# Optimization experiments

Hardware: AMD Instinct MI355X
Metric: run time of the kernel (lower is better)

## Reference

```python
import jax, jax.numpy as jnp
from jax import lax
import numpy as np

D_MODEL = 1024
BATCH = 8
SEQ = 8192
DEPTH = 2

GRID_W = 64
CTX_LEN = 256
N_BRANCH = 3
GLA_HEADS = 4
GLA_DK = 64
GLA_DV = 128
GLA_GATE_RANK = 16
GLA_GATE_NORM = 16.0
GLA_CHUNK = 64
MLA_HEADS = 8
MLA_Q_LORA = 256
MLA_KV_LORA = 128
MLA_NOPE = 64
MLA_ROPE = 32
MLA_DV = 64
ROPE_THETA = 10000.0
ROPE_FREQS = MLA_ROPE // 4
Q_BLOCK = 128
SC_W = 512
D_FF = 2816
NORM_EPS = 1e-6
IN_SIZES = (GLA_HEADS * GLA_DK, GLA_HEADS * GLA_DK, GLA_HEADS * GLA_DV, GLA_HEADS * GLA_DV,
            2 * GLA_GATE_RANK, MLA_Q_LORA, MLA_KV_LORA, MLA_ROPE, SC_W, SC_W, SC_W,
            N_BRANCH * D_MODEL)
IN_W = sum(IN_SIZES)


def rms_norm(x, g):
    xf = x.astype(jnp.float32)
    y = xf * lax.rsqrt(jnp.mean(xf * xf, axis=-1, keepdims=True) + NORM_EPS)
    return (y * g).astype(x.dtype)


def modulate(h, shift, scale):
    return h * (1.0 + scale) + shift


def flip(t):
    return jnp.flip(t, axis=1)


def split_proj(p):
    idx = np.cumsum(IN_SIZES)[:-1].tolist()
    return jnp.split(p, idx, axis=-1)


def dwconv3(u, w):
    L = u.shape[1]
    up = jnp.pad(u, ((0, 0), (1, 1), (0, 0)))
    return up[:, 0:L] * w[0] + up[:, 1:L + 1] * w[1] + up[:, 2:L + 2] * w[2]


def axial_rope(rows):
    row = jnp.repeat(jnp.arange(rows, dtype=jnp.float32), GRID_W)
    col = jnp.tile(jnp.arange(GRID_W, dtype=jnp.float32), rows)
    inv = ROPE_THETA ** (-jnp.arange(ROPE_FREQS, dtype=jnp.float32) / ROPE_FREQS)
    ang = jnp.stack([row[:, None] * inv, col[:, None] * inv], axis=1)
    return jnp.cos(ang), jnp.sin(ang)


def apply_rope(x, cos, sin):
    xr = x.reshape(x.shape[:-1] + (2, 2, ROPE_FREQS)).astype(jnp.float32)
    x0, x1 = xr[..., 0, :], xr[..., 1, :]
    out = jnp.stack([x0 * cos - x1 * sin, x1 * cos + x0 * sin], axis=-2)
    return out.reshape(x.shape).astype(x.dtype)


def gla_heads(t, dh):
    return t.reshape(t.shape[0], t.shape[1], GLA_HEADS, dh)


def gla_log_decay(lr, w2, b2):
    z = (lr @ w2 + b2).astype(jnp.float32)
    return gla_heads(jax.nn.log_sigmoid(z) / GLA_GATE_NORM, GLA_DK)


def gla_chunked(q, k, v, log_a, s0):
    B, L, H, DK = q.shape
    DV = v.shape[-1]
    nc = L // GLA_CHUNK
    to_chunks = lambda t: t.reshape(B, nc, GLA_CHUNK, H, t.shape[-1])
    qc, kc, vc = to_chunks(q), to_chunks(k), to_chunks(v)
    b = jnp.cumsum(to_chunks(log_a).astype(jnp.float32), axis=2)
    b_last = b[:, :, -1:]
    q_in = qc * jnp.exp(b)
    k_in = kc * jnp.exp(-b)
    k_st = kc * jnp.exp(b_last - b)
    lower = jnp.tril(jnp.ones((GLA_CHUNK, GLA_CHUNK), dtype=bool))
    a_intra = jnp.where(lower, jnp.einsum('bnihd,bnjhd->bnhij', q_in, k_in), 0.0)
    o_intra = jnp.einsum('bnhij,bnjhv->bnihv', a_intra, vc)
    u = jnp.einsum('bnjhd,bnjhv->bnhdv', k_st, vc)
    decay = jnp.exp(b_last[:, :, 0])

    def step(s, xs):
        q_n, d_n, u_n = xs
        o_n = jnp.einsum('bihd,bhdv->bihv', q_n, s)
        return d_n[..., None] * s + u_n, o_n

    s_fin, o_inter = lax.scan(step, s0.astype(jnp.float32),
                              (q_in.swapaxes(0, 1), decay.swapaxes(0, 1), u.swapaxes(0, 1)))
    o = o_intra + o_inter.swapaxes(0, 1)
    return o.reshape(B, L, H, DV).astype(v.dtype), s_fin


def gla_final_state(k, v, log_a):
    b = jnp.cumsum(log_a.astype(jnp.float32), axis=1)
    return jnp.einsum('blhd,blhv->bhdv', k * jnp.exp(b[:, -1:] - b), v)


def gla_branch(q_a, k_a, v_a, r_a, alr, lp, s_f0, s_b0):
    B, L = q_a.shape[:2]
    q = gla_heads(q_a, GLA_DK) * GLA_DK ** -0.5
    k = gla_heads(k_a, GLA_DK)
    v = gla_heads(v_a, GLA_DV)
    lr_f, lr_b = jnp.split(alr, 2, axis=-1)
    la_f = gla_log_decay(lr_f, lp['w_gk2'][0], lp['b_gk2'][0])
    la_b = gla_log_decay(lr_b, lp['w_gk2'][1], lp['b_gk2'][1])
    o_f, _ = gla_chunked(q, k, v, la_f, s_f0)
    o_b, _ = gla_chunked(flip(q), flip(k), flip(v), flip(la_b), s_b0)
    o = rms_norm(o_f + flip(o_b), lp['gla_norm_g'].reshape(GLA_HEADS, GLA_DV))
    return (o.reshape(B, L, GLA_HEADS * GLA_DV) * jax.nn.silu(r_a)) @ lp['w_br_a']


def mla_q(cq, lp, rope):
    B, L = cq.shape[:2]
    q = (rms_norm(cq, lp['mla_q_norm_g']) @ lp['w_uq']).reshape(B, L, MLA_HEADS, MLA_NOPE + MLA_ROPE)
    if rope is not None:
        q_rope = apply_rope(q[..., MLA_NOPE:], rope[0][:, None], rope[1][:, None])
        q = jnp.concatenate([q[..., :MLA_NOPE], q_rope], axis=-1)
    return q * (MLA_NOPE + MLA_ROPE) ** -0.5


def mla_kv(ckv, kr, lp, rope):
    B, L = ckv.shape[:2]
    kv = (rms_norm(ckv, lp['mla_kv_norm_g']) @ lp['w_ukv']).reshape(B, L, MLA_HEADS, MLA_NOPE + MLA_DV)
    k_nope, v = kv[..., :MLA_NOPE], kv[..., MLA_NOPE:]
    if rope is not None:
        kr = apply_rope(kr, rope[0], rope[1])
    k_rope = jnp.broadcast_to(kr[:, :, None, :], (B, L, MLA_HEADS, MLA_ROPE))
    return jnp.concatenate([k_nope, k_rope], axis=-1), v


def softmax_attend(q, k, v):
    s = jnp.einsum('bqhd,bkhd->bhqk', q, k).astype(jnp.float32)
    p = jax.nn.softmax(s, axis=-1).astype(v.dtype)
    return jnp.einsum('bhqk,bkhv->bqhv', p, v)


def blocked_attend(q, k, v):
    B, L, H, Dq = q.shape
    qb = q.reshape(B, L // Q_BLOCK, Q_BLOCK, H, Dq).swapaxes(0, 1)
    o = lax.map(lambda qq: softmax_attend(qq, k, v), qb)
    return o.swapaxes(0, 1).reshape(B, L, H, v.shape[-1])


def short_conv_branch(sb, sc, sx, lp):
    return (sb * dwconv3(sc * sx, lp['sc_w'])) @ lp['w_br_c']


def merge_branches(y_a, y_b, y_c, gates, lp):
    g_a, g_b, g_c = jnp.split(jax.nn.sigmoid(gates), N_BRANCH, axis=-1)
    return (g_a * y_a + g_b * y_b + g_c * y_c) @ lp['w_o']


def context_memory(proj_c, lp):
    _, k_a, v_a, _, alr, _, ckv, kr, _, _, _, _ = split_proj(proj_c)
    k = gla_heads(k_a, GLA_DK)
    v = gla_heads(v_a, GLA_DV)
    lr_f, lr_b = jnp.split(alr, 2, axis=-1)
    s_f = gla_final_state(k, v, gla_log_decay(lr_f, lp['w_gk2'][0], lp['b_gk2'][0]))
    s_b = gla_final_state(flip(k), flip(v), flip(gla_log_decay(lr_b, lp['w_gk2'][1], lp['b_gk2'][1])))
    k_m, v_m = mla_kv(ckv, kr, lp, None)
    return (k_m, v_m, s_f, s_b)


def latent_mixers(proj, lp, rope, mem):
    k_ctx, v_ctx, s_f, s_b = mem
    q_a, k_a, v_a, r_a, alr, cq, ckv, kr, sb, sc, sx, gates = split_proj(proj)
    y_a = gla_branch(q_a, k_a, v_a, r_a, alr, lp, s_f, s_b)
    q = mla_q(cq, lp, rope)
    k, v = mla_kv(ckv, kr, lp, rope)
    o = blocked_attend(q, jnp.concatenate([k, k_ctx], axis=1), jnp.concatenate([v, v_ctx], axis=1))
    y_b = o.reshape(o.shape[0], o.shape[1], MLA_HEADS * MLA_DV) @ lp['w_br_b']
    y_c = short_conv_branch(sb, sc, sx, lp)
    return merge_branches(y_a, y_b, y_c, gates, lp)


def context_mixers(proj_c, lp, mem):
    k_ctx, v_ctx, _, _ = mem
    q_a, k_a, v_a, r_a, alr, cq, _, _, sb, sc, sx, gates = split_proj(proj_c)
    zero = jnp.zeros((proj_c.shape[0], GLA_HEADS, GLA_DK, GLA_DV), jnp.float32)
    y_a = gla_branch(q_a, k_a, v_a, r_a, alr, lp, zero, zero)
    o = softmax_attend(mla_q(cq, lp, None), k_ctx, v_ctx)
    y_b = o.reshape(o.shape[0], o.shape[1], MLA_HEADS * MLA_DV) @ lp['w_br_b']
    y_c = short_conv_branch(sb, sc, sx, lp)
    return merge_branches(y_a, y_b, y_c, gates, lp)


def conv_ffn(h, lp):
    g = dwconv3(h @ lp['w_ffn_gate'], lp['ffn_conv_w']) + lp['ffn_conv_b']
    return (jax.nn.silu(g) * (h @ lp['w_ffn_up'])) @ lp['w_ffn_down']


def setup_inputs(seed: int = 0) -> dict:
    key = jax.random.key(seed)
    ks = iter(jax.random.split(key, 32))

    def nrm(shape, scale):
        return jax.random.normal(next(ks), shape, jnp.float32) * scale

    def gain(shape):
        return 1.0 + nrm(shape, 0.05)

    L = DEPTH
    D = D_MODEL
    return {
        'x': nrm((BATCH, SEQ, D), 1.0),
        'c': nrm((BATCH, D), 1.0),
        'ctx': nrm((BATCH, CTX_LEN, D), 1.0),
        'c_ctx': nrm((D,), 1.0),
        'w_ada': nrm((L, D, 6 * D), 0.5 * D ** -0.5),
        'b_ada': nrm((L, 6 * D), 0.02),
        'norm1_g': gain((L, D)),
        'w_in': nrm((L, D, IN_W), D ** -0.5),
        'w_gk2': nrm((L, 2, GLA_GATE_RANK, GLA_HEADS * GLA_DK), GLA_GATE_RANK ** -0.5),
        'b_gk2': nrm((L, 2, GLA_HEADS * GLA_DK), 0.1),
        'gla_norm_g': gain((L, GLA_HEADS * GLA_DV)),
        'mla_q_norm_g': gain((L, MLA_Q_LORA)),
        'w_uq': nrm((L, MLA_Q_LORA, MLA_HEADS * (MLA_NOPE + MLA_ROPE)), MLA_Q_LORA ** -0.5),
        'mla_kv_norm_g': gain((L, MLA_KV_LORA)),
        'w_ukv': nrm((L, MLA_KV_LORA, MLA_HEADS * (MLA_NOPE + MLA_DV)), MLA_KV_LORA ** -0.5),
        'sc_w': nrm((L, 3, SC_W), 3 ** -0.5),
        'w_br_a': nrm((L, GLA_HEADS * GLA_DV, D), (GLA_HEADS * GLA_DV) ** -0.5),
        'w_br_b': nrm((L, MLA_HEADS * MLA_DV, D), (MLA_HEADS * MLA_DV) ** -0.5),
        'w_br_c': nrm((L, SC_W, D), SC_W ** -0.5),
        'w_o': nrm((L, D, D), D ** -0.5),
        'norm2_g': gain((L, D)),
        'w_ffn_gate': nrm((L, D, D_FF), D ** -0.5),
        'w_ffn_up': nrm((L, D, D_FF), D ** -0.5),
        'ffn_conv_w': nrm((L, 3, D_FF), 3 ** -0.5),
        'ffn_conv_b': nrm((L, D_FF), 0.02),
        'w_ffn_down': nrm((L, D_FF, D), D_FF ** -0.5),
        'final_norm_g': gain((D,)),
    }


def reference(x, c, ctx, c_ctx, w_ada, b_ada, norm1_g, w_in, w_gk2, b_gk2, gla_norm_g,
              mla_q_norm_g, w_uq, mla_kv_norm_g, w_ukv, sc_w, w_br_a, w_br_b, w_br_c, w_o,
              norm2_g, w_ffn_gate, w_ffn_up, ffn_conv_w, ffn_conv_b, w_ffn_down, final_norm_g):
    rows = x.shape[1] // GRID_W
    rope = axial_rope(rows)
    xc = ctx
    for l in range(DEPTH):
        last = l == DEPTH - 1
        lp = {
            'w_gk2': w_gk2[l], 'b_gk2': b_gk2[l], 'gla_norm_g': gla_norm_g[l],
            'mla_q_norm_g': mla_q_norm_g[l], 'w_uq': w_uq[l],
            'mla_kv_norm_g': mla_kv_norm_g[l], 'w_ukv': w_ukv[l], 'sc_w': sc_w[l],
            'w_br_a': w_br_a[l], 'w_br_b': w_br_b[l], 'w_br_c': w_br_c[l], 'w_o': w_o[l],
            'w_ffn_gate': w_ffn_gate[l], 'w_ffn_up': w_ffn_up[l], 'ffn_conv_w': ffn_conv_w[l],
            'ffn_conv_b': ffn_conv_b[l], 'w_ffn_down': w_ffn_down[l],
        }
        mod = jax.nn.silu(c) @ w_ada[l] + b_ada[l]
        mod_c = jax.nn.silu(c_ctx) @ w_ada[l] + b_ada[l]
        sh1, sc1, g1, sh2, sc2, g2 = jnp.split(mod[:, None, :], 6, axis=-1)
# ... rest of the reference not shown
```

## Files before the change

### kernel.hip

```cpp
#include <hip/hip_runtime.h>
#include <hip/hip_cooperative_groups.h>
#include <cstdio>
#include <cstdint>
namespace cg = cooperative_groups;

typedef unsigned short u16;
typedef __attribute__((ext_vector_type(8))) short bf16x8;
typedef __attribute__((ext_vector_type(4))) float f32x4;
typedef __attribute__((ext_vector_type(16))) float f32x16;

#ifndef SINGLE_LAUNCH
#define SINGLE_LAUNCH 1
#endif

constexpr int DM = 1024, SEQ = 8192, CTXL = 256, NBATCH = 8, INW = 6592, INWP = 6656, DFF = 2816;
constexpr int C_QA = 0, C_KA = 256, C_VA = 512, C_RA = 1024, C_ALR = 1536, C_CQ = 1568, C_CKV = 1824,
              C_KR = 1952, C_SB = 1984, C_SC = 2496, C_SX = 3008, C_GATE = 3520;
constexpr int NKEY = SEQ + CTXL;
constexpr int NCHUNK = NKEY / 64;
constexpr float EPS = 1e-6f;
constexpr int LDS_BYTES = 65536 + 256;
constexpr int SLOT_OFF = 65536;
constexpr int NPH_PER = 11;
constexpr int NBG = 4;
// ... 9 lines not shown
constexpr size_t W_BRC = W_BRB + 1024 * 512;
constexpr size_t W_O = W_BRC + 1024 * 512;
constexpr size_t W_GU = W_O + 1024 * 1024;
constexpr size_t W_DN = W_GU + (size_t)5632 * 1024;
constexpr size_t W_LAYER = W_DN + (size_t)1024 * 2816;

struct KArgs {
  const float* in[27];
  float* out;
  char* ws;
};
struct Params {
  const float* in[27];
  float* out;
  float* xc;
  u16* wt;
  float* mod;
  float* rope;
  int* ctr;
  float* rstdq;
  float* rstdkv;
  float* dec;
  u16* proj;
  u16* h;
  u16* m;
  u16* q;
  u16* kf;
  u16* vt;
  u16* uc;
  u16* gq;
  u16* ss;
};
constexpr size_t al256(size_t v) { return (v + 255) & ~(size_t)255; }
constexpr size_t O_CTR = 0;
constexpr size_t O_MOD = al256(O_CTR + 4096);
constexpr size_t O_ROPE = al256(O_MOD + (size_t)2 * 9 * 6144 * 4);
constexpr size_t O_XC = al256(O_ROPE + 1024 * 2 * 4);
constexpr size_t O_RSQ = al256(O_XC + (size_t)NBATCH * CTXL * DM * 4);
constexpr size_t O_RSKV = al256(O_RSQ + (size_t)RG * 4);
constexpr size_t O_DEC = al256(O_RSKV + (size_t)RG * 4);
constexpr size_t O_WT = al256(O_DEC + (size_t)NBG * NCHUNK * 4 * 2 * 64 * 4);
constexpr size_t O_PROJ = al256(O_WT + 2 * W_LAYER * 2);
constexpr size_t O_H = al256(O_PROJ + (size_t)RG * INW * 2);
constexpr size_t O_M = O_H + (size_t)RG * DM * 2;
constexpr size_t O_Q = al256(O_M + (size_t)RG * DM * 2);
constexpr size_t O_KF = al256(O_Q + (size_t)RG * 768 * 2);
constexpr size_t O_VT = al256(O_KF + (size_t)NBG * 8 * NKEY * 96 * 2);
constexpr size_t O_UC = al256(O_VT + (size_t)NBG * 8 * 64 * NKEY * 2);
constexpr size_t O_GQ = al256(O_UC + (size_t)RG * 512 * 2);
constexpr size_t O_SS = al256(O_GQ + (size_t)RG * 1024 * 2);
constexpr size_t WS_END = al256(O_SS + (size_t)NBG * NCHUNK * 4 * 2 * 8192 * 2);
static_assert(WS_END <= ((size_t)1 << 30), "workspace layout must fit 1 GiB");

extern __shared__ __attribute__((aligned(16))) char smem[];

typedef __bf16 hbf2 __attribute__((ext_vector_type(2)));
typedef float hf2 __attribute__((ext_vector_type(2)));
__device__ __forceinline__ unsigned pack2(float a, float b) {
  hf2 v = {a, b};
  return __builtin_bit_cast(unsigned, __builtin_convertvector(v, hbf2));
}
__device__ __forceinline__ u16 f2bf(float f) { return (u16)(pack2(f, 0.f) & 0xffffu); }
__device__ __forceinline__ float bf2f(u16 h) { return __uint_as_float(((unsigned)h) << 16); }
__device__ __forceinline__ float bflo(unsigned u) { return __uint_as_float(u << 16); }
__device__ __forceinline__ float bfhi(unsigned u) { return __uint_as_float(u & 0xffff0000u); }
__device__ __forceinline__ float silu_f(float x) { return x / (1.f + __expf(-x)); }
__device__ __forceinline__ float sigmoid_f(float x) { return 1.f / (1.f + __expf(-x)); }

// ... 261 lines not shown
        a4 += sc[4096 + k] * w; a5 += sc[5120 + k] * w; a6 += sc[6144 + k] * w; a7 += sc[7168 + k] * w;
        a8 += sc[8192 + k] * w;
      }
      float* rr = red + kg * 288 + cn;
      rr[0] = a0; rr[32] = a1; rr[64] = a2; rr[96] = a3; rr[128] = a4; rr[160] = a5; rr[192] = a6; rr[224] = a7; rr[256] = a8;
      __syncthreads();
      for (int e = tid; e < 288; e += 256) {
        float s = 0.f;
#pragma unroll
        for (int g8 = 0; g8 < 8; ++g8) s += red[g8 * 288 + e];
        const int v = e >> 5, n = cg_ * 32 + (e & 31);
        p.mod[((size_t)l * 9 + v) * 6144 + n] = s + p.in[5][l * 6144 + n];
      }
    } else {
      for (int e = tid; e < 1024; e += 256) {
        const int pos = e >> 3, f = e & 7;
        const float inv = (f == 0) ? 1.0f : (f == 1) ? 0.31622776601683794f : (f == 2) ? 0.1f : (f == 3) ? 0.031622776601683794f
                        : (f == 4) ? 0.01f : (f == 5) ? 0.0031622776601683794f : (f == 6) ? 0.001f : 0.00031622776601683794f;
        const float ang = (float)pos * inv;
        double s, c; sincos_d((double)ang, s, c);
        p.rope[e * 2] = (float)c; p.rope[e * 2 + 1] = (float)s;
      }
    }
  });
}

__device__ void phase_norm(const Params& p, int l, int g, int which, int* ctr) {
  const int nitems = RG / 16;
  const float* gam = (which == 0 ? p.in[6] : p.in[20]) + l * DM;
  const int shoff = which == 0 ? 0 : 3072, scoff = which == 0 ? 1024 : 4096;
  const int from_input = (which == 0 && l == 0);
  for (int it = blockIdx.x; it < nitems; it += gridDim.x) {
    const int lane = TIDX & 63, wid = TIDX >> 6;
    for (int rr = 0; rr < 4; ++rr) {
      const int r = it * 16 + wid * 4 + rr;
      const float* xr = xsrc_row_ptr(p, g, r, from_input);
      const float* mrow = p.mod + ((size_t)l * 9 + mod_index(p, g, r)) * 6144;
      float4 v[4]; float ss = 0.f;
#pragma unroll
      for (int i = 0; i < 4; ++i) {
        v[i] = *(const float4*)(xr + lane * 4 + i * 256);
        ss += v[i].x * v[i].x + v[i].y * v[i].y + v[i].z * v[i].z + v[i].w * v[i].w;
      }
      ss = wave_sum(ss);
      const float rstd = rsqrtf(ss * (1.f / 1024.f) + EPS);
#pragma unroll
      for (int i = 0; i < 4; ++i) {
        const int c = lane * 4 + i * 256;
        const float4 gg = *(const float4*)(gam + c);
        const float4 sh = *(const float4*)(mrow + shoff + c);
        const float4 sc = *(const float4*)(mrow + scoff + c);
        uint2 o;
        o.x = pack2(v[i].x * rstd * gg.x * (1.f + sc.x) + sh.x, v[i].y * rstd * gg.y * (1.f + sc.y) + sh.y);
        o.y = pack2(v[i].z * rstd * gg.z * (1.f + sc.z) + sh.z, v[i].w * rstd * gg.w * (1.f + sc.w) + sh.w);
        *(uint2*)(p.h + (size_t)r * DM + c) = o;
      }
    }
  }
}

__device__ void phase_proj(const Params& p, int l, int* ctr) {
  const int MT = RG / 128, NT = INWP / 128;
  const u16* W = p.wt + (size_t)l * W_LAYER + W_IN;
  run_q8(ctr, GEMM_CNT(MT, NT), [&](int q_, int j_) {
    int mt, nt; tile_order(j_, mlo(q_ + 1, MT) - mlo(q_, MT), NT, mt, nt); mt += mlo(q_, MT);
    f32x4 acc[4][4];
    gemm_core<4>(p.h + (size_t)mt * 128 * DM, DM, W + (size_t)nt * 128 * DM, DM, DM, acc);
    EPI_VARS
    uint2 o[4][4];
#pragma unroll
    for (int wi = 0; wi < 4; ++wi)
#pragma unroll
      for (int xi = 0; xi < 4; ++xi) {
        o[wi][xi].x = pack2(acc[wi][xi][0], acc[wi][xi][1]); o[wi][xi].y = pack2(acc[wi][xi][2], acc[wi][xi][3]);
      }
    if (nt * 128 + wc_ * 64 < INW)
      store_tile_bf16<4>(o, p.proj + (size_t)(mt * 128 + wr_ * 64) * INW + nt * 128 + wc_ * 64, INW);
  });
}

__device__ void postproj_rows(const Params& p, int l, int it) {
  const int lane = TIDX & 63, wid = TIDX >> 6;
  const float* scw = p.in[15] + (size_t)l * 3 * 512;
  for (int rr = 0; rr < 4; ++rr) {
    const int r = it * 16 + wid * 4 + rr;
    int bl, pos, isctx; rowinfo(r, NBG, bl, pos, isctx);
    const u16* pr = p.proj + (size_t)r * INW;
    {
      const uint2 u = *(const uint2*)(pr + C_CQ + lane * 4);
      const float a = bflo(u.x), b = bfhi(u.x), c = bflo(u.y), d = bfhi(u.y);
      float ss = wave_sum(a * a + b * b + c * c + d * d);
      if (lane == 0) p.rstdq[r] = rsqrtf(ss * (1.f / 256.f) + EPS);
    }
    {
      const unsigned u = *(const unsigned*)(pr + C_CKV + lane * 2);
      const float a = bflo(u), b = bfhi(u);
      float ss = wave_sum(a * a + b * b);
      if (lane == 0) p.rstdkv[r] = rsqrtf(ss * (1.f / 128.f) + EPS);
    }
    {
      const int idx = lane & 31;
      const float val = bf2f(pr[C_KR + idx]);
      const float partner = __shfl_xor(val, 8);
      float o = val;
      if (!isctx) {
        const int axis = idx >> 4, half = (idx >> 3) & 1, f = idx & 7;
        const int pa = axis ? (pos & 63) : (pos >> 6);
        const float c = p.rope[(pa * 8 + f) * 2], s = p.rope[(pa * 8 + f) * 2 + 1];
        o = half ? (val * c + partner * s) : (val * c - partner * s);
      }
      const int j = isctx ? SEQ + pos : pos;
      const u16 ob = f2bf(o);
      if (lane < 32) {
#pragma unroll
        for (int hd = 0; hd < 8; ++hd)
          p.kf[((size_t)(bl * 8 + hd) * NKEY + j) * 96 + 64 + idx] = ob;
      }
    }
    {
      const int L = isctx ? CTXL : SEQ;
      const int c0 = lane * 8;
      const uint4 sb = *(const uint4*)(pr + C_SB + c0);
      const uint4 sc1 = *(const uint4*)(pr + C_SC + c0);
      const uint4 sx1 = *(const uint4*)(pr + C_SX + c0);
      uint4 sc0 = make_uint4(0, 0, 0, 0), sx0 = sc0, sc2 = sc0, sx2 = sc0;
      if (pos > 0) { sc0 = *(const uint4*)(pr - INW + C_SC + c0); sx0 = *(const uint4*)(pr - INW + C_SX + c0); }
      if (pos < L - 1) { sc2 = *(const uint4*)(pr + INW + C_SC + c0); sx2 = *(const uint4*)(pr + INW + C_SX + c0); }
      const float4 w0a = *(const float4*)(scw + c0), w0b = *(const float4*)(scw + c0 + 4);
      const float4 w1a = *(const float4*)(scw + 512 + c0), w1b = *(const float4*)(scw + 512 + c0 + 4);
      const float4 w2a = *(const float4*)(scw + 1024 + c0), w2b = *(const float4*)(scw + 1024 + c0 + 4);
      uint4 o;
#define UC2(SBW, A0, X0, A1, X1, A2, X2, W0L, W0H, W1L, W1H, W2L, W2H) \
      pack2(bflo(SBW) * (W0L * bflo(A0) * bflo(X0) + W1L * bflo(A1) * bflo(X1) + W2L * bflo(A2) * bflo(X2)), \
            bfhi(SBW) * (W0H * bfhi(A0) * bfhi(X0) + W1H * bfhi(A1) * bfhi(X1) + W2H * bfhi(A2) * bfhi(X2)))
      o.x = UC2(sb.x, sc0.x, sx0.x, sc1.x, sx1.x, sc2.x, sx2.x, w0a.x, w0a.y, w1a.x, w1a.y, w2a.x, w2a.y);
      o.y = UC2(sb.y, sc0.y, sx0.y, sc1.y, sx1.y, sc2.y, sx2.y, w0a.z, w0a.w, w1a.z, w1a.w, w2a.z, w2a.w);
      o.z = UC2(sb.z, sc0.z, sx0.z, sc1.z, sx1.z, sc2.z, sx2.z, w0b.x, w0b.y, w1b.x, w1b.y, w2b.x, w2b.y);
      o.w = UC2(sb.w, sc0.w, sx0.w, sc1.w, sx1.w, sc2.w, sx2.w, w0b.z, w0b.w, w1b.z, w1b.w, w2b.z, w2b.w);
#undef UC2
      *(uint4*)(p.uc + (size_t)r * 512 + c0) = o;
    }
  }
}

__device__ __forceinline__ float logsig16(float z) {
  return (fminf(z, 0.f) - log1pf(__expf(-fabsf(z)))) * (1.f / 16.f);
}

__device__ void gla_prep(const Params& p, int l, int it) {
  const int tid = TIDX, lane = tid & 63, wid = tid >> 6;
  const int bl = it / (NCHUNK * 4), rem = it % (NCHUNK * 4), cidx = rem >> 2, h = rem & 3;
  const int r0 = chunk_row(bl, cidx, NBG);
  float* lr = (float*)smem;
  float* tot = (float*)(smem + 8192);
  u16* vT = (u16*)(smem + 10752);
  u16* kTf = (u16*)(smem + 29184);
  u16* kTb = (u16*)(smem + 38400);
  {
    const int t = tid >> 2, c8 = (tid & 3) * 8;
    const uint4 u = *(const uint4*)(p.proj + (size_t)(r0 + t) * INW + C_ALR + c8);
// ... 88 lines not shown
      for (int e = 0; e < 16; ++e) acc[e] = 0.f;
#pragma unroll
      for (int s = 0; s < 4; ++s) {
        const bf16x8 a = *(const bf16x8*)(vT + (32 * wid + l31) * 72 + 16 * s + 8 * hh);
        const bf16x8 b = *(const bf16x8*)(kT + (32 * dkt + l31) * 72 + 16 * s + 8 * hh);
        acc = __builtin_amdgcn_mfma_f32_32x32x16_bf16(a, b, acc, 0, 0, 0);
      }
      float* up = U + (cb + dir) * 8192;
#pragma unroll
      for (int e = 0; e < 16; ++e) {
        const int dv = 32 * wid + (e & 3) + 8 * (e >> 2) + 4 * hh;
        up[dv * 64 + 32 * dkt + l31] = acc[e];
      }
    }
  }
}

__device__ void phase_postproj(const Params& p, int l, int* ctr) {
  const int n_prep = NBG * NCHUNK * 4, n_rows = RG / 16;
  run_q8(ctr, QA_CNT(n_prep + n_rows), [&](int q_, int j_) {
    const int it = QA_ID(q_, j_);
    if (it < n_prep) gla_prep(p, l, it);
    else postproj_rows(p, l, it - n_prep);
  });
}

__device__ void gla_scan(const Params& p, int it) {
  const int tid = TIDX;
  const int sl = it & 7, dir = (it >> 3) & 1, h = (it >> 4) & 3, bl = it >> 6;
  const int e0 = sl * 1024 + tid * 4;
  const int dk = e0 & 63;
  const float* U = (const float*)p.h;
  f32x4 S = {0.f, 0.f, 0.f, 0.f};
#pragma unroll 4
  for (int step = 0; step < NCHUNK; ++step) {
    const int cidx = dir ? (NCHUNK - 1 - step) : (step < 4 ? 128 + step : step - 4);
    const size_t base = ((size_t)(bl * NCHUNK + cidx) * 4 + h) * 2 + dir;
    const f32x4 u4 = *(const f32x4*)(U + base * 8192 + e0);
    const f32x4 d4 = *(const f32x4*)(p.dec + base * 64 + dk);
    uint2 o; o.x = pack2(S[0], S[1]); o.y = pack2(S[2], S[3]);
    *(uint2*)(p.ss + base * 8192 + e0) = o;
    S = d4 * S + u4;
  }
}

__device__ void q_tile(const Params& p, int l, int t) {
  const int MT = RG / 128;
  const int nt = t / MT, mt = t % MT;
  f32x4 acc[4][4];
  gemm_core<4>(p.proj + (size_t)mt * 128 * INW + C_CQ, INW, p.wt + (size_t)l * W_LAYER + W_UQ + (size_t)nt * 128 * 256, 256, 256, acc);
  EPI_VARS
  const float QS = 0.10206207261596577f * 1.4426950408889634f;
  int bl, pos0, isctx; rowinfo(mt * 128, NBG, bl, pos0, isctx);
  float rsq[4];
  uint2 qo[4][4];
#pragma unroll
  for (int xi = 0; xi < 4; ++xi) rsq[xi] = p.rstdq[mt * 128 + EPI_TR(xi)] * QS;
#pragma unroll
  for (int xi = 0; xi < 4; ++xi) {
    const int tr = EPI_TR(xi), r = mt * 128 + tr, pos = pos0 + tr;
    const float rs = rsq[xi];
#pragma unroll
    for (int wi = 0; wi < 4; ++wi) {
      const int n16 = (nt * 128 + wc_ * 64 + wi * 16) >> 4;
      const int m6 = n16 % 6;
      float v0 = acc[wi][xi][0] * rs, v1 = acc[wi][xi][1] * rs, v2 = acc[wi][xi][2] * rs, v3 = acc[wi][xi][3] * rs;
      if (m6 >= 4 && !isctx) {
        const float p0 = __shfl_xor(v0, 32), p1 = __shfl_xor(v1, 32), p2 = __shfl_xor(v2, 32), p3 = __shfl_xor(v3, 32);
        const int pa = (m6 == 5) ? (pos & 63) : (pos >> 6);
        const int f0 = (fq_ & 1) * 4;
        const float* rp = p.rope + (pa * 8 + f0) * 2;
        const float4 cs01 = *(const float4*)rp, cs23 = *(const float4*)(rp + 4);
        const float sg = (fq_ >= 2) ? 1.f : -1.f;
        v0 = v0 * cs01.x + sg * p0 * cs01.y;
        v1 = v1 * cs01.z + sg * p1 * cs01.w;
// ... 360 lines not shown
      for (int wi = 0; wi < 4; ++wi) xv[wi] = *(const float4*)(xs + nt * 128 + EPI_NN(wi));
#pragma unroll
      for (int wi = 0; wi < 4; ++wi) {
        float4 o;
        o.x = xv[wi].x + gv[wi].x * acc[wi][xi][0]; o.y = xv[wi].y + gv[wi].y * acc[wi][xi][1];
        o.z = xv[wi].z + gv[wi].z * acc[wi][xi][2]; o.w = xv[wi].w + gv[wi].w * acc[wi][xi][3];
        *(float4*)(xd + nt * 128 + EPI_NN(wi)) = o;
      }
    }
  });
}

__device__ void phase_gu(const Params& p, int l, int* ctr) {
  const int MT = RG / 128, NT = 44;
  const u16* W = p.wt + (size_t)l * W_LAYER + W_GU;
  run_q8(ctr, GEMM_CNT(MT, NT), [&](int q_, int j_) {
    int mt, nt; tile_order(j_, mlo(q_ + 1, MT) - mlo(q_, MT), NT, mt, nt); mt += mlo(q_, MT);
    f32x4 acc[4][4];
    gemm_core<4>(p.h + (size_t)mt * 128 * DM, DM, W + (size_t)nt * 128 * DM, DM, DM, acc);
    EPI_VARS
    u16* dst = p.proj + (nt >= 22 ? (size_t)RG * DFF : 0);
    const int nb = (nt >= 22 ? nt - 22 : nt) * 128;
    uint2 o[4][4];
#pragma unroll
    for (int wi = 0; wi < 4; ++wi)
#pragma unroll
      for (int xi = 0; xi < 4; ++xi) {
        o[wi][xi].x = pack2(acc[wi][xi][0], acc[wi][xi][1]); o[wi][xi].y = pack2(acc[wi][xi][2], acc[wi][xi][3]);
      }
    store_tile_bf16<4>(o, dst + (size_t)(mt * 128 + wr_ * 64) * DFF + nb + wc_ * 64, DFF);
  });
}

__device__ void phase_act(const Params& p, int l, int* ctr) {
  const int nitems = RG / 8;
  const float* cw = p.in[23] + (size_t)l * 3 * DFF;
  const float* cb = p.in[24] + (size_t)l * DFF;
  const u16* G = p.proj;
  u16* UP = p.proj + (size_t)RG * DFF;
  for (int it = blockIdx.x; it < nitems; it += gridDim.x) {
    for (int e = TIDX; e < 8 * 352; e += 256) {
      const int rr = e / 352, c0 = (e % 352) * 8;
      const int r = it * 8 + rr;
      int bl, pos, isctx; rowinfo(r, NBG, bl, pos, isctx);
      const int L = isctx ? CTXL : SEQ;
      const u16* gp = G + (size_t)r * DFF + c0;
      const uint4 g1 = *(const uint4*)gp;
      uint4 g0 = make_uint4(0, 0, 0, 0), g2 = g0;
      if (pos > 0) g0 = *(const uint4*)(gp - DFF);
      if (pos < L - 1) g2 = *(const uint4*)(gp + DFF);
      const uint4 uu = *(const uint4*)(UP + (size_t)r * DFF + c0);
      const float4 w0a = *(const float4*)(cw + c0), w0b = *(const float4*)(cw + c0 + 4);
      const float4 w1a = *(const float4*)(cw + DFF + c0), w1b = *(const float4*)(cw + DFF + c0 + 4);
      const float4 w2a = *(const float4*)(cw + 2 * DFF + c0), w2b = *(const float4*)(cw + 2 * DFF + c0 + 4);
      const float4 ba = *(const float4*)(cb + c0), bb = *(const float4*)(cb + c0 + 4);
      uint4 o;
#define ACT2(G0, G1, G2, UU, W0L, W0H, W1L, W1H, W2L, W2H, BL, BH) \
      pack2(silu_f(W0L * bflo(G0) + W1L * bflo(G1) + W2L * bflo(G2) + BL) * bflo(UU), \
            silu_f(W0H * bfhi(G0) + W1H * bfhi(G1) + W2H * bfhi(G2) + BH) * bfhi(UU))
      o.x = ACT2(g0.x, g1.x, g2.x, uu.x, w0a.x, w0a.y, w1a.x, w1a.y, w2a.x, w2a.y, ba.x, ba.y);
      o.y = ACT2(g0.y, g1.y, g2.y, uu.y, w0a.z, w0a.w, w1a.z, w1a.w, w2a.z, w2a.w, ba.z, ba.w);
      o.z = ACT2(g0.z, g1.z, g2.z, uu.z, w0b.x, w0b.y, w1b.x, w1b.y, w2b.x, w2b.y, bb.x, bb.y);
      o.w = ACT2(g0.w, g1.w, g2.w, uu.w, w0b.z, w0b.w, w1b.z, w1b.w, w2b.z, w2b.w, bb.z, bb.w);
#undef ACT2
      *(uint4*)(UP + (size_t)r * DFF + c0) = o;
    }
  }
}

__device__ void phase_final(const Params& p, int* ctr) {
  const int nitems = NBATCH * SEQ / 16;
  const float* gam = p.in[26];
  for (int it = blockIdx.x; it < nitems; it += gridDim.x) {
    const int lane = TIDX & 63, wid = TIDX >> 6;
    for (int rr = 0; rr < 4; ++rr) {
      float* xr = p.out + ((size_t)it * 16 + wid * 4 + rr) * DM;
      float4 v[4]; float ss = 0.f;
#pragma unroll
      for (int i = 0; i < 4; ++i) {
        v[i] = *(const float4*)(xr + lane * 4 + i * 256);
        ss += v[i].x * v[i].x + v[i].y * v[i].y + v[i].z * v[i].z + v[i].w * v[i].w;
      }
      ss = wave_sum(ss);
      const float rstd = rsqrtf(ss * (1.f / 1024.f) + EPS);
#pragma unroll
      for (int i = 0; i < 4; ++i) {
        const int c = lane * 4 + i * 256;
        const float4 gg = *(const float4*)(gam + c);
        float4 o; o.x = v[i].x * rstd * gg.x; o.y = v[i].y * rstd * gg.y; o.z = v[i].z * rstd * gg.z; o.w = v[i].w * rstd * gg.w;
        *(float4*)(xr + c) = o;
      }
    }
  }
}

__device__ void run_phase(const Params& p, int ph, int* ctr) {
  if (ph == 0) { phase0(p, ctr); return; }
  if (ph == NPHASES - 1) { phase_final(p, ctr); return; }
  const int idx = ph - 1, lg = idx / NPH_PER, sub = idx % NPH_PER;
  const int l = lg / NGRP, g = lg % NGRP;
  switch (sub) {
    case 0: phase_norm(p, l, g, 0, ctr); break;
    case 1: phase_proj(p, l, ctr); break;
    case 2: phase_postproj(p, l, ctr); break;
    case 3: phase_qkv(p, l, ctr); break;
    case 4: phase_attn(p, l, ctr); break;
    case 5: phase_merge(p, l, ctr); break;
    case 6: phase_resid(p, l, g, 0, ctr); break;
    case 7: phase_norm(p, l, g, 1, ctr); break;
    case 8: phase_gu(p, l, ctr); break;
    case 9: phase_act(p, l, ctr); break;
    default: phase_resid(p, l, g, 1, ctr); break;
  }
}

__global__ void __launch_bounds__(256, 2) mega_kernel(KArgs ka, int ph_lo, int ph_hi, int coop) {
  Params p;
#pragma unroll
  for (int i = 0; i < 27; ++i) p.in[i] = ka.in[i];
  p.out = ka.out;
  char* ws = ka.ws;
  p.ctr = (int*)(ws + O_CTR); p.mod = (float*)(ws + O_MOD); p.rope = (float*)(ws + O_ROPE); p.xc = (float*)(ws + O_XC);
  p.rstdq = (float*)(ws + O_RSQ); p.rstdkv = (float*)(ws + O_RSKV); p.dec = (float*)(ws + O_DEC); p.wt = (u16*)(ws + O_WT);
  p.proj = (u16*)(ws + O_PROJ); p.h = (u16*)(ws + O_H); p.m = (u16*)(ws + O_M); p.q = (u16*)(ws + O_Q);
  p.kf = (u16*)(ws + O_KF); p.vt = (u16*)(ws + O_VT); p.uc = (u16*)(ws + O_UC); p.gq = (u16*)(ws + O_GQ);
  p.ss = (u16*)(ws + O_SS);
  for (int ph = ph_lo; ph < ph_hi; ++ph) {
#ifdef PROBE_MASK
    const int nrep = (ph > 0 && ph < NPHASES - 1 && ((PROBE_MASK >> ((ph - 1) % NPH_PER)) & 1)) ? 2 : 1;
#else
    const int nrep = 1;
#endif
    for (int rep = 0; rep < nrep; ++rep) {
      if (rep) cg::this_grid().sync();
      run_phase(p, ph, p.ctr + rep * 512 + ph * 8);
    }
    if (coop && ph + 1 < ph_hi) cg::this_grid().sync();
  }
}

static inline size_t align_up(size_t v) { return (v + 255) & ~(size_t)255; }

extern "C" void kernel_launch(void* const* d_in, const int* in_sizes, int n_in, void* d_out, int out_size,
                              void* d_ws, size_t ws_size, hipStream_t stream) {
  static int grid_blocks = 0;
  if (!grid_blocks) {
    int dev = 0, cus = 0, per_cu = 0;
    hipGetDevice(&dev);
    hipDeviceGetAttribute(&cus, hipDeviceAttributeMultiprocessorCount, dev);
    hipFuncSetAttribute((const void*)mega_kernel, hipFuncAttributeMaxDynamicSharedMemorySize, LDS_BYTES);
    hipOccupancyMaxActiveBlocksPerMultiprocessor(&per_cu, (const void*)mega_kernel, 256, LDS_BYTES);
    if (per_cu < 1) per_cu = 1;
    if (per_cu > 2) per_cu = 2;
    grid_blocks = cus * per_cu;
  }
  KArgs p{};
  for (int i = 0; i < 27; ++i) p.in[i] = (const float*)d_in[i];
  p.out = (float*)d_out;
  p.ws = (char*)d_ws;
  if (ws_size < WS_END) { fprintf(stderr, "workspace too small: %zu < %zu\n", ws_size, (size_t)WS_END); return; }
  hipMemsetAsync((char*)d_ws + O_CTR, 0, 4096, stream);
#if SINGLE_LAUNCH
  int lo = 0, hi = NPHASES, coop = 1;
  void* args[] = {&p, &lo, &hi, &coop};
  hipError_t e = hipLaunchCooperativeKernel((const void*)mega_kernel, dim3(grid_blocks), dim3(256), args, LDS_BYTES, stream);
  if (e != hipSuccess) fprintf(stderr, "cooperative launch failed: %s (grid %d)\n", hipGetErrorString(e), grid_blocks);
#else
  for (int ph = 0; ph < NPHASES; ++ph)
    hipLaunchKernelGGL(mega_kernel, dim3(grid_blocks), dim3(256), LDS_BYTES, stream, p, ph, ph + 1, 0);
#endif
}
```

Measured before the change: 15.96 ms.

## Replace grid sync with hierarchical XCD barrier and batch loads in elementwise phases

Swaps the cooperative-groups grid sync between phases for a custom two-level barrier: blocks first count in per-XCD counters, then one leader per XCD joins a top-level counter. It also hoists and batches global loads in the norm, post-projection, state-scan, activation and final-norm phases to expose more memory-level parallelism. The barrier relies on hardware XCC id registers, relaxed atomics with explicit fences, and a spin timeout. A bug there could cause hangs or memory-ordering races, and the extra live values raise register pressure.

```diff
diff --git a/kernel.hip b/kernel.hip
--- a/kernel.hip
+++ b/kernel.hip
@@ -65,8 +65,10 @@
   u16* ss;
 };
 constexpr size_t al256(size_t v) { return (v + 255) & ~(size_t)255; }
+constexpr size_t XCD_BAR_BYTES = 3456 * 4;
 constexpr size_t O_CTR = 0;
-constexpr size_t O_MOD = al256(O_CTR + 4096);
+constexpr size_t O_BAR = O_CTR + 4096;
+constexpr size_t O_MOD = al256(O_BAR + XCD_BAR_BYTES);
 constexpr size_t O_ROPE = al256(O_MOD + (size_t)2 * 9 * 6144 * 4);
 constexpr size_t O_XC = al256(O_ROPE + 1024 * 2 * 4);
 constexpr size_t O_RSQ = al256(O_XC + (size_t)NBATCH * CTXL * DM * 4);
@@ -394,28 +396,34 @@
   const int from_input = (which == 0 && l == 0);
   for (int it = blockIdx.x; it < nitems; it += gridDim.x) {
     const int lane = TIDX & 63, wid = TIDX >> 6;
+    const int r0 = it * 16 + wid * 4;
+    const float* xr = xsrc_row_ptr(p, g, r0, from_input);
+    const float* mrow = p.mod + ((size_t)l * 9 + mod_index(p, g, r0)) * 6144;
+    float4 v[4][4], gg[4], sh[4], sc[4];
+#pragma unroll
+    for (int rr = 0; rr < 4; ++rr)
+#pragma unroll
+      for (int i = 0; i < 4; ++i) v[rr][i] = *(const float4*)(xr + (size_t)rr * DM + lane * 4 + i * 256);
+#pragma unroll
+    for (int i = 0; i < 4; ++i) {
+      const int c = lane * 4 + i * 256;
+      gg[i] = *(const float4*)(gam + c); sh[i] = *(const float4*)(mrow + shoff + c); sc[i] = *(const float4*)(mrow + scoff + c);
+    }
+#pragma unroll
     for (int rr = 0; rr < 4; ++rr) {
-      const int r = it * 16 + wid * 4 + rr;
-      const float* xr = xsrc_row_ptr(p, g, r, from_input);
-      const float* mrow = p.mod + ((size_t)l * 9 + mod_index(p, g, r)) * 6144;
-      float4 v[4]; float ss = 0.f;
-#pragma unroll
-      for (int i = 0; i < 4; ++i) {
-        v[i] = *(const float4*)(xr + lane * 4 + i * 256);
-        ss += v[i].x * v[i].x + v[i].y * v[i].y + v[i].z * v[i].z + v[i].w * v[i].w;
-      }
+      float ss = 0.f;
+#pragma unroll
+      for (int i = 0; i < 4; ++i)
+        ss += v[rr][i].x * v[rr][i].x + v[rr][i].y * v[rr][i].y + v[rr][i].z * v[rr][i].z + v[rr][i].w * v[rr][i].w;
       ss = wave_sum(ss);
       const float rstd = rsqrtf(ss * (1.f / 1024.f) + EPS);
 #pragma unroll
       for (int i = 0; i < 4; ++i) {
         const int c = lane * 4 + i * 256;
-        const float4 gg = *(const float4*)(gam + c);
-        const float4 sh = *(const float4*)(mrow + shoff + c);
-        const float4 sc = *(const float4*)(mrow + scoff + c);
         uint2 o;
-        o.x = pack2(v[i].x * rstd * gg.x * (1.f + sc.x) + sh.x, v[i].y * rstd * gg.y * (1.f + sc.y) + sh.y);
-        o.y = pack2(v[i].z * rstd * gg.z * (1.f + sc.z) + sh.z, v[i].w * rstd * gg.w * (1.f + sc.w) + sh.w);
-        *(uint2*)(p.h + (size_t)r * DM + c) = o;
+        o.x = pack2(v[rr][i].x * rstd * gg[i].x * (1.f + sc[i].x) + sh[i].x, v[rr][i].y * rstd * gg[i].y * (1.f + sc[i].y) + sh[i].y);
+        o.y = pack2(v[rr][i].z * rstd * gg[i].z * (1.f + sc[i].z) + sh[i].z, v[rr][i].w * rstd * gg[i].w * (1.f + sc[i].w) + sh[i].w);
+        *(uint2*)(p.h + (size_t)(r0 + rr) * DM + c) = o;
       }
     }
   }
@@ -448,21 +456,32 @@
     const int r = it * 16 + wid * 4 + rr;
     int bl, pos, isctx; rowinfo(r, NBG, bl, pos, isctx);
     const u16* pr = p.proj + (size_t)r * INW;
+    const int Lr = isctx ? CTXL : SEQ;
+    const int c0 = lane * 8;
+    const uint2 u_cq = *(const uint2*)(pr + C_CQ + lane * 4);
+    const unsigned u_ckv = *(const unsigned*)(pr + C_CKV + lane * 2);
+    const u16 u_kr = pr[C_KR + (lane & 31)];
+    const uint4 sb = *(const uint4*)(pr + C_SB + c0);
+    const uint4 sc1 = *(const uint4*)(pr + C_SC + c0);
+    const uint4 sx1 = *(const uint4*)(pr + C_SX + c0);
+    uint4 sc0 = make_uint4(0, 0, 0, 0), sx0 = sc0, sc2 = sc0, sx2 = sc0;
+    if (pos > 0) { sc0 = *(const uint4*)(pr - INW + C_SC + c0); sx0 = *(const uint4*)(pr - INW + C_SX + c0); }
+    if (pos < Lr - 1) { sc2 = *(const uint4*)(pr + INW + C_SC + c0); sx2 = *(const uint4*)(pr + INW + C_SX + c0); }
     {
-      const uint2 u = *(const uint2*)(pr + C_CQ + lane * 4);
+      const uint2 u = u_cq;
       const float a = bflo(u.x), b = bfhi(u.x), c = bflo(u.y), d = bfhi(u.y);
       float ss = wave_sum(a * a + b * b + c * c + d * d);
       if (lane == 0) p.rstdq[r] = rsqrtf(ss * (1.f / 256.f) + EPS);
     }
     {
-      const unsigned u = *(const unsigned*)(pr + C_CKV + lane * 2);
+      const unsigned u = u_ckv;
       const float a = bflo(u), b = bfhi(u);
       float ss = wave_sum(a * a + b * b);
       if (lane == 0) p.rstdkv[r] = rsqrtf(ss * (1.f / 128.f) + EPS);
     }
     {
       const int idx = lane & 31;
-      const float val = bf2f(pr[C_KR + idx]);
+      const float val = bf2f(u_kr);
       const float partner = __shfl_xor(val, 8);
       float o = val;
       if (!isctx) {
@@ -480,14 +499,6 @@
       }
     }
     {
-      const int L = isctx ? CTXL : SEQ;
-      const int c0 = lane * 8;
-      const uint4 sb = *(const uint4*)(pr + C_SB + c0);
-      const uint4 sc1 = *(const uint4*)(pr + C_SC + c0);
-      const uint4 sx1 = *(const uint4*)(pr + C_SX + c0);
-      uint4 sc0 = make_uint4(0, 0, 0, 0), sx0 = sc0, sc2 = sc0, sx2 = sc0;
-      if (pos > 0) { sc0 = *(const uint4*)(pr - INW + C_SC + c0); sx0 = *(const uint4*)(pr - INW + C_SX + c0); }
-      if (pos < L - 1) { sc2 = *(const uint4*)(pr + INW + C_SC + c0); sx2 = *(const uint4*)(pr + INW + C_SX + c0); }
       const float4 w0a = *(const float4*)(scw + c0), w0b = *(const float4*)(scw + c0 + 4);
       const float4 w1a = *(const float4*)(scw + 512 + c0), w1b = *(const float4*)(scw + 512 + c0 + 4);
       const float4 w2a = *(const float4*)(scw + 1024 + c0), w2b = *(const float4*)(scw + 1024 + c0 + 4);
@@ -642,15 +653,25 @@
   const int dk = e0 & 63;
   const float* U = (const float*)p.h;
   f32x4 S = {0.f, 0.f, 0.f, 0.f};
-#pragma unroll 4
-  for (int step = 0; step < NCHUNK; ++step) {
-    const int cidx = dir ? (NCHUNK - 1 - step) : (step < 4 ? 128 + step : step - 4);
-    const size_t base = ((size_t)(bl * NCHUNK + cidx) * 4 + h) * 2 + dir;
-    const f32x4 u4 = *(const f32x4*)(U + base * 8192 + e0);
-    const f32x4 d4 = *(const f32x4*)(p.dec + base * 64 + dk);
-    uint2 o; o.x = pack2(S[0], S[1]); o.y = pack2(S[2], S[3]);
-    *(uint2*)(p.ss + base * 8192 + e0) = o;
-    S = d4 * S + u4;
+  for (int s0 = 0; s0 < NCHUNK; s0 += 12) {
+    f32x4 u4[12], d4[12];
+#pragma unroll
+    for (int j = 0; j < 12; ++j) {
+      const int step = s0 + j;
+      const int cidx = dir ? (NCHUNK - 1 - step) : (step < 4 ? 128 + step : step - 4);
+      const size_t base = ((size_t)(bl * NCHUNK + cidx) * 4 + h) * 2 + dir;
+      u4[j] = *(const f32x4*)(U + base * 8192 + e0);
+      d4[j] = *(const f32x4*)(p.dec + base * 64 + dk);
+    }
+#pragma unroll
+    for (int j = 0; j < 12; ++j) {
+      const int step = s0 + j;
+      const int cidx = dir ? (NCHUNK - 1 - step) : (step < 4 ? 128 + step : step - 4);
+      const size_t base = ((size_t)(bl * NCHUNK + cidx) * 4 + h) * 2 + dir;
+      uint2 o; o.x = pack2(S[0], S[1]); o.y = pack2(S[2], S[3]);
+      *(uint2*)(p.ss + base * 8192 + e0) = o;
+      S = d4[j] * S + u4[j];
+    }
   }
 }
 
@@ -1077,6 +1098,34 @@
   });
 }
 
+struct ActIn { uint4 g0, g1, g2, uu; float4 w0a, w0b, w1a, w1b, w2a, w2b, ba, bb; };
+__device__ __forceinline__ void act_load(ActIn& a, const u16* G, const u16* UP, const float* cw, const float* cb, int r, int c0) {
+  int bl, pos, isctx; rowinfo(r, NBG, bl, pos, isctx);
+  const int L = isctx ? CTXL : SEQ;
+  const u16* gp = G + (size_t)r * DFF + c0;
+  a.g1 = *(const uint4*)gp;
+  a.g0 = make_uint4(0, 0, 0, 0); a.g2 = a.g0;
+  if (pos > 0) a.g0 = *(const uint4*)(gp - DFF);
+  if (pos < L - 1) a.g2 = *(const uint4*)(gp + DFF);
+  a.uu = *(const uint4*)(UP + (size_t)r * DFF + c0);
+  a.w0a = *(const float4*)(cw + c0); a.w0b = *(const float4*)(cw + c0 + 4);
+  a.w1a = *(const float4*)(cw + DFF + c0); a.w1b = *(const float4*)(cw + DFF + c0 + 4);
+  a.w2a = *(const float4*)(cw + 2 * DFF + c0); a.w2b = *(const float4*)(cw + 2 * DFF + c0 + 4);
+  a.ba = *(const float4*)(cb + c0); a.bb = *(const float4*)(cb + c0 + 4);
+}
+__device__ __forceinline__ uint4 act_compute(const ActIn& a) {
+  uint4 o;
+#define ACT2(G0, G1, G2, UU, W0L, W0H, W1L, W1H, W2L, W2H, BL, BH) \
+  pack2(silu_f(W0L * bflo(G0) + W1L * bflo(G1) + W2L * bflo(G2) + BL) * bflo(UU), \
+        silu_f(W0H * bfhi(G0) + W1H * bfhi(G1) + W2H * bfhi(G2) + BH) * bfhi(UU))
+  o.x = ACT2(a.g0.x, a.g1.x, a.g2.x, a.uu.x, a.w0a.x, a.w0a.y, a.w1a.x, a.w1a.y, a.w2a.x, a.w2a.y, a.ba.x, a.ba.y);
+  o.y = ACT2(a.g0.y, a.g1.y, a.g2.y, a.uu.y, a.w0a.z, a.w0a.w, a.w1a.z, a.w1a.w, a.w2a.z, a.w2a.w, a.ba.z, a.ba.w);
+  o.z = ACT2(a.g0.z, a.g1.z, a.g2.z, a.uu.z, a.w0b.x, a.w0b.y, a.w1b.x, a.w1b.y, a.w2b.x, a.w2b.y, a.bb.x, a.bb.y);
+  o.w = ACT2(a.g0.w, a.g1.w, a.g2.w, a.uu.w, a.w0b.z, a.w0b.w, a.w1b.z, a.w1b.w, a.w2b.z, a.w2b.w, a.bb.z, a.bb.w);
+#undef ACT2
+  return o;
+}
+
 __device__ void phase_act(const Params& p, int l, int* ctr) {
   const int nitems = RG / 8;
   const float* cw = p.in[23] + (size_t)l * 3 * DFF;
@@ -1084,31 +1133,18 @@
   const u16* G = p.proj;
   u16* UP = p.proj + (size_t)RG * DFF;
   for (int it = blockIdx.x; it < nitems; it += gridDim.x) {
-    for (int e = TIDX; e < 8 * 352; e += 256) {
-      const int rr = e / 352, c0 = (e % 352) * 8;
-      const int r = it * 8 + rr;
-      int bl, pos, isctx; rowinfo(r, NBG, bl, pos, isctx);
-      const int L = isctx ? CTXL : SEQ;
-      const u16* gp = G + (size_t)r * DFF + c0;
-      const uint4 g1 = *(const uint4*)gp;
-      uint4 g0 = make_uint4(0, 0, 0, 0), g2 = g0;
-      if (pos > 0) g0 = *(const uint4*)(gp - DFF);
-      if (pos < L - 1) g2 = *(const uint4*)(gp + DFF);
-      const uint4 uu = *(const uint4*)(UP + (size_t)r * DFF + c0);
-      const float4 w0a = *(const float4*)(cw + c0), w0b = *(const float4*)(cw + c0 + 4);
-      const float4 w1a = *(const float4*)(cw + DFF + c0), w1b = *(const float4*)(cw + DFF + c0 + 4);
-      const float4 w2a = *(const float4*)(cw + 2 * DFF + c0), w2b = *(const float4*)(cw + 2 * DFF + c0 + 4);
-      const float4 ba = *(const float4*)(cb + c0), bb = *(const float4*)(cb + c0 + 4);
-      uint4 o;
-#define ACT2(G0, G1, G2, UU, W0L, W0H, W1L, W1H, W2L, W2H, BL, BH) \
-      pack2(silu_f(W0L * bflo(G0) + W1L * bflo(G1) + W2L * bflo(G2) + BL) * bflo(UU), \
-            silu_f(W0H * bfhi(G0) + W1H * bfhi(G1) + W2H * bfhi(G2) + BH) * bfhi(UU))
-      o.x = ACT2(g0.x, g1.x, g2.x, uu.x, w0a.x, w0a.y, w1a.x, w1a.y, w2a.x, w2a.y, ba.x, ba.y);
-      o.y = ACT2(g0.y, g1.y, g2.y, uu.y, w0a.z, w0a.w, w1a.z, w1a.w, w2a.z, w2a.w, ba.z, ba.w);
-      o.z = ACT2(g0.z, g1.z, g2.z, uu.z, w0b.x, w0b.y, w1b.x, w1b.y, w2b.x, w2b.y, bb.x, bb.y);
-      o.w = ACT2(g0.w, g1.w, g2.w, uu.w, w0b.z, w0b.w, w1b.z, w1b.w, w2b.z, w2b.w, bb.z, bb.w);
-#undef ACT2
-      *(uint4*)(UP + (size_t)r * DFF + c0) = o;
+    const int tid = TIDX;
+    for (int k = 0; k < 12; k += 2) {
+      const int e0 = tid + k * 256, e1 = e0 + 256;
+      const bool two = (k + 1 < 11);
+      const int r0 = it * 8 + e0 / 352, c00 = (e0 % 352) * 8;
+      const int r1 = it * 8 + (two ? e1 / 352 : 0), c01 = two ? (e1 % 352) * 8 : 0;
+      ActIn a0, a1;
+      act_load(a0, G, UP, cw, cb, r0, c00);
+      act_load(a1, G, UP, cw, cb, r1, c01);
+      const uint4 o0 = act_compute(a0), o1 = act_compute(a1);
+      *(uint4*)(UP + (size_t)r0 * DFF + c00) = o0;
+      if (two) *(uint4*)(UP + (size_t)r1 * DFF + c01) = o1;
     }
   }
 }
@@ -1118,25 +1154,91 @@
   const float* gam = p.in[26];
   for (int it = blockIdx.x; it < nitems; it += gridDim.x) {
     const int lane = TIDX & 63, wid = TIDX >> 6;
+    float* xr = p.out + ((size_t)it * 16 + wid * 4) * DM;
+    float4 v[4][4], gg[4];
+#pragma unroll
+    for (int rr = 0; rr < 4; ++rr)
+#pragma unroll
+      for (int i = 0; i < 4; ++i) v[rr][i] = *(const float4*)(xr + (size_t)rr * DM + lane * 4 + i * 256);
+#pragma unroll
+    for (int i = 0; i < 4; ++i) gg[i] = *(const float4*)(gam + lane * 4 + i * 256);
+#pragma unroll
     for (int rr = 0; rr < 4; ++rr) {
-      float* xr = p.out + ((size_t)it * 16 + wid * 4 + rr) * DM;
-      float4 v[4]; float ss = 0.f;
-#pragma unroll
-      for (int i = 0; i < 4; ++i) {
-        v[i] = *(const float4*)(xr + lane * 4 + i * 256);
-        ss += v[i].x * v[i].x + v[i].y * v[i].y + v[i].z * v[i].z + v[i].w * v[i].w;
-      }
+      float ss = 0.f;
+#pragma unroll
+      for (int i = 0; i < 4; ++i)
+        ss += v[rr][i].x * v[rr][i].x + v[rr][i].y * v[rr][i].y + v[rr][i].z * v[rr][i].z + v[rr][i].w * v[rr][i].w;
       ss = wave_sum(ss);
       const float rstd = rsqrtf(ss * (1.f / 1024.f) + EPS);
 #pragma unroll
       for (int i = 0; i < 4; ++i) {
-        const int c = lane * 4 + i * 256;
-        const float4 gg = *(const float4*)(gam + c);
-        float4 o; o.x = v[i].x * rstd * gg.x; o.y = v[i].y * rstd * gg.y; o.z = v[i].z * rstd * gg.z; o.w = v[i].w * rstd * gg.w;
-        *(float4*)(xr + c) = o;
-      }
-    }
-  }
+        float4 o; o.x = v[rr][i].x * rstd * gg[i].x; o.y = v[rr][i].y * rstd * gg[i].y; o.z = v[rr][i].z * rstd * gg[i].z; o.w = v[rr][i].w * rstd * gg[i].w;
+        *(float4*)(xr + (size_t)rr * DM + lane * 4 + i * 256) = o;
+      }
+    }
+  }
+}
+
+#define XB_TMO      128
+#define XB_XCNT(j)  (256  + 64 * (j))
+#define XB_XSUB(j)  (1280 + 64 * (j))
+#define XB_XGEN(j)  (2304 + 64 * (j))
+#define XB_TOP      3328
+#define XB_TOPGEN   3392
+#define XCD_BAR_WORDS 3456
+#define XB_SPIN_CAP (1u << 22)
+#define LAS __attribute__((address_space(3)))
+__device__ __forceinline__ unsigned xb_ld(unsigned* p)              { return __hip_atomic_load(p, __ATOMIC_RELAXED, __HIP_MEMORY_SCOPE_AGENT); }
+__device__ __forceinline__ unsigned xb_add(unsigned* p, unsigned v) { return __hip_atomic_fetch_add(p, v, __ATOMIC_RELAXED, __HIP_MEMORY_SCOPE_AGENT); }
+__device__ __forceinline__ unsigned xb_xcc_id() { return (unsigned)__builtin_amdgcn_s_getreg((3 << 11) | 20) & 0xFu; }
+#define XB_SPIN(cond, bar) do { unsigned _sp = 0; while (cond) { __builtin_amdgcn_s_sleep(1); \
+    if ((++_sp & 255u) == 0u) { if (xb_ld(&(bar)[XB_TMO])) break; if (_sp > XB_SPIN_CAP) { atomicAdd(&(bar)[XB_TMO], 1u); break; } } } } while (0)
+struct XcdBarrier { unsigned* bar; unsigned x; volatile LAS unsigned* st; };
+__device__ __forceinline__ XcdBarrier xcd_barrier_post(unsigned* bar, volatile LAS unsigned* st) {
+  XcdBarrier b; b.bar = bar; b.x = xb_xcc_id(); b.st = st;
+  if (threadIdx.x == 0) (void)xb_add(&bar[XB_XCNT(b.x)], 1u);
+  return b;
+}
+__device__ __forceinline__ void xcd_barrier_complete(unsigned* bar, unsigned x, unsigned& nloc, unsigned& nx) {
+  const unsigned G = gridDim.x * gridDim.y * gridDim.z;
+  unsigned sum, cnt, mine, sp = 0u;
+  for (;;) {
+    sum = 0u; cnt = 0u; mine = 0u;
+#pragma unroll
+    for (unsigned j = 0; j < 16; ++j) { const unsigned c = xb_ld(&bar[XB_XCNT(j)]); sum += c; cnt += (c > 0u) ? 1u : 0u; mine = (j == x) ? c : mine; }
+    if (sum == G) break;
+    __builtin_amdgcn_s_sleep(1);
+    if ((++sp & 255u) == 0u) { if (xb_ld(&bar[XB_TMO])) break; if (sp > XB_SPIN_CAP) { atomicAdd(&bar[XB_TMO], 1u); break; } }
+  }
+  nloc = mine > 0u ? mine : 1u; nx = cnt > 0u ? cnt : 1u;
+}
+__device__ __forceinline__ void xcd_barrier(const XcdBarrier& b) {
+  asm volatile("s_waitcnt vmcnt(0)" ::: "memory");
+  __syncthreads();
+  if (threadIdx.x == 0) {
+    unsigned* bar = b.bar;
+    __builtin_amdgcn_s_waitcnt(0);
+    unsigned nloc = b.st[0], nx = b.st[1];
+    if (nloc == 0u) { xcd_barrier_complete(bar, b.x, nloc, nx); b.st[0] = nloc; b.st[1] = nx; }
+    const unsigned old = xb_add(&bar[XB_XSUB(b.x)], 1u);
+    const unsigned gen = old / nloc;
+    if (old + 1u == (gen + 1u) * nloc) {
+      __builtin_amdgcn_fence(__ATOMIC_RELEASE, "agent");
+      asm volatile("s_waitcnt vmcnt(0)" ::: "memory");
+      const unsigned og = xb_add(&bar[XB_TOP], 1u);
+      const unsigned tg = og / nx;
+      if (og + 1u == (tg + 1u) * nx) xb_add(&bar[XB_TOPGEN], 1u);
+      else XB_SPIN(xb_ld(&bar[XB_TOPGEN]) == tg, bar);
+      __builtin_amdgcn_fence(__ATOMIC_ACQUIRE, "agent");
+      xb_add(&bar[XB_XGEN(b.x)], 1u);
+      asm volatile("s_waitcnt vmcnt(0)" ::: "memory");
+    } else {
+      XB_SPIN(xb_ld(&bar[XB_XGEN(b.x)]) == gen, bar);
+      __builtin_amdgcn_fence(__ATOMIC_ACQUIRE, "agent");
+      asm volatile("s_waitcnt vmcnt(0)" ::: "memory");
+    }
+  }
+  __syncthreads();
 }
 
 __device__ void run_phase(const Params& p, int ph, int* ctr) {
@@ -1170,6 +1272,12 @@
   p.proj = (u16*)(ws + O_PROJ); p.h = (u16*)(ws + O_H); p.m = (u16*)(ws + O_M); p.q = (u16*)(ws + O_Q);
   p.kf = (u16*)(ws + O_KF); p.vt = (u16*)(ws + O_VT); p.uc = (u16*)(ws + O_UC); p.gq = (u16*)(ws + O_GQ);
   p.ss = (u16*)(ws + O_SS);
+  volatile LAS unsigned* st = (volatile LAS unsigned*)(smem + SLOT_OFF + 64);
+  if (threadIdx.x == 0) { st[0] = 0u; st[1] = 0u; }
+  __syncthreads();
+  XcdBarrier xb;
+  xb.bar = (unsigned*)(ws + O_BAR); xb.x = 0; xb.st = st;
+  if (coop) xb = xcd_barrier_post((unsigned*)(ws + O_BAR), st);
   for (int ph = ph_lo; ph < ph_hi; ++ph) {
 #ifdef PROBE_MASK
     const int nrep = (ph > 0 && ph < NPHASES - 1 && ((PROBE_MASK >> ((ph - 1) % NPH_PER)) & 1)) ? 2 : 1;
@@ -1177,10 +1285,13 @@
     const int nrep = 1;
 #endif
     for (int rep = 0; rep < nrep; ++rep) {
-      if (rep) cg::this_grid().sync();
+      if (rep) xcd_barrier(xb);
       run_phase(p, ph, p.ctr + rep * 512 + ph * 8);
     }
-    if (coop && ph + 1 < ph_hi) cg::this_grid().sync();
+    if (coop && ph + 1 < ph_hi) {
+      if (ph == ph_lo) cg::this_grid().sync();
+      else xcd_barrier(xb);
+    }
   }
 }
 
@@ -1204,7 +1315,7 @@
   p.out = (float*)d_out;
   p.ws = (char*)d_ws;
   if (ws_size < WS_END) { fprintf(stderr, "workspace too small: %zu < %zu\n", ws_size, (size_t)WS_END); return; }
-  hipMemsetAsync((char*)d_ws + O_CTR, 0, 4096, stream);
+  hipMemsetAsync((char*)d_ws + O_CTR, 0, 4096 + XCD_BAR_BYTES, stream);
 #if SINGLE_LAUNCH
   int lo = 0, hi = NPHASES, coop = 1;
   void* args[] = {&p, &lo, &hi, &coop};
```

Result: faster. 14.35 ms (-10.0%).
